# Optimization experiments

Measured on AMD Instinct MI355X. Metric: run time of the kernel, lower is better.

Reference implementation:

```python
"""Two-layer hybrid decoder trunk (parallel gated token mixers, Griffin-style merge).

Per layer i (pre-RMSNorm, plain residual adds):
  h = RMSNorm(x)
  z = h @ W_in                       single combined input projection whose columns are split into
       [conformer GLU value | conformer GLU gate | shortconv B | shortconv C | shortconv V |
        merge gate A | merge gate B]
  branch A (Conformer conv module): GLU -> causal depthwise conv (width 31) -> LayerNorm over
       channels -> swish -> pointwise projection to D_MODEL
  branch B (LFM2-style short conv): B * causal_dwconv_w3(C * V) -> projection to D_MODEL
  merge: sigmoid(gA) * yA + sigmoid(gB) * yB, then one output projection W_o, residual add
  channel mixer: RMSNorm -> up-projection to (gate, value) -> causal depthwise conv (width 3) on
       the gate path -> GELU(gate) * value -> down-projection, residual add
  per-layer embedding: x += sigmoid(RMSNorm(x) @ W_pg) * (p[i] @ W_p)
Final RMSNorm.

Inputs: x (BATCH, SEQ, D_MODEL) f32, p (DEPTH, BATCH, SEQ, PLE_DIM) f32, stacked per-layer weights.
Output: (BATCH, SEQ, D_MODEL).
"""
import jax, jax.numpy as jnp
from jax import lax

D_MODEL = 1024
BATCH = 2
SEQ = 8192
DEPTH = 2

PLE_DIM = 256
D_CONF = D_MODEL // 2
D_SC = D_MODEL // 2
CONF_KERNEL = 31
SC_KERNEL = 3
FFN_KERNEL = 3
D_FF = 2816
EPS = 1e-6

W_IN_COLS = 2 * D_CONF + 3 * D_SC + 2 * D_MODEL


def rmsnorm(x, g):
    xf = x.astype(jnp.float32)
    y = xf * lax.rsqrt(jnp.mean(xf * xf, axis=-1, keepdims=True) + EPS)
    return (y * g.astype(jnp.float32)).astype(x.dtype)


def layernorm(x, g, b):
    xf = x.astype(jnp.float32)
    mu = jnp.mean(xf, axis=-1, keepdims=True)
    var = jnp.mean(jnp.square(xf - mu), axis=-1, keepdims=True)
    y = (xf - mu) * lax.rsqrt(var + EPS)
    return (y * g.astype(jnp.float32) + b.astype(jnp.float32)).astype(x.dtype)


def causal_dwconv(u, w):
    """Causal depthwise conv over positions. u: (B, S, C), w: (K, C); w[K-1] hits position t."""
    k, c = w.shape
    return lax.conv_general_dilated(
        u, w[:, None, :].astype(u.dtype),
        window_strides=(1,), padding=[(k - 1, 0)],
        dimension_numbers=("NWC", "WIO", "NWC"),
        feature_group_count=c)


def setup_inputs(seed: int = 0) -> dict:
    key = jax.random.key(seed)
    ks = jax.random.split(key, 24)
    f32 = jnp.float32

    def dense(k, shape, fan_in):
        return jax.random.normal(k, shape, f32) * (fan_in ** -0.5)

    def gain(k, shape):
        return 1.0 + 0.05 * jax.random.normal(k, shape, f32)

    def small(k, shape):
        return 0.02 * jax.random.normal(k, shape, f32)

    L = DEPTH
    return {
        "x": jax.random.normal(ks[0], (BATCH, SEQ, D_MODEL), f32),
        "p": jax.random.normal(ks[1], (DEPTH, BATCH, SEQ, PLE_DIM), f32),
        "g_mix": gain(ks[2], (L, D_MODEL)),
        "w_in": dense(ks[3], (L, D_MODEL, W_IN_COLS), D_MODEL),
        "b_gate": small(ks[4], (L, 2 * D_MODEL)),
        "conv_a_w": dense(ks[5], (L, CONF_KERNEL, D_CONF), CONF_KERNEL),
        "conv_a_b": small(ks[6], (L, D_CONF)),
        "ln_a_g": gain(ks[7], (L, D_CONF)),
        "ln_a_b": small(ks[8], (L, D_CONF)),
        "w_a_out": dense(ks[9], (L, D_CONF, D_MODEL), D_CONF),
        "conv_b_w": dense(ks[10], (L, SC_KERNEL, D_SC), SC_KERNEL),
        "w_b_out": dense(ks[11], (L, D_SC, D_MODEL), D_SC),
        "w_o": dense(ks[12], (L, D_MODEL, D_MODEL), D_MODEL),
        "g_ffn": gain(ks[13], (L, D_MODEL)),
        "w_up": dense(ks[14], (L, D_MODEL, 2 * D_FF), D_MODEL),
        "conv_f_w": dense(ks[15], (L, FFN_KERNEL, D_FF), FFN_KERNEL),
        "conv_f_b": small(ks[16], (L, D_FF)),
        "w_down": dense(ks[17], (L, D_FF, D_MODEL), D_FF),
        "g_ple": gain(ks[18], (L, D_MODEL)),
        "w_ple": dense(ks[19], (L, PLE_DIM, D_MODEL), PLE_DIM),
        "w_ple_gate": dense(ks[20], (L, D_MODEL, D_MODEL), D_MODEL),
        "g_final": gain(ks[21], (D_MODEL,)),
    }


def reference(x, p, g_mix, w_in, b_gate, conv_a_w, conv_a_b, ln_a_g, ln_a_b, w_a_out,
              conv_b_w, w_b_out, w_o, g_ffn, w_up, conv_f_w, conv_f_b, w_down,
              g_ple, w_ple, w_ple_gate, g_final):
    o1 = D_CONF
    o2 = o1 + D_CONF
    o3 = o2 + D_SC
    o4 = o3 + D_SC
    o5 = o4 + D_SC
    o6 = o5 + D_MODEL
    for i in range(DEPTH):
        h = rmsnorm(x, g_mix[i])
        z = jnp.einsum("bsd,dn->bsn", h, w_in[i])
        a_val, a_gt = z[..., :o1], z[..., o1:o2]
        sc_b, sc_c, sc_v = z[..., o2:o3], z[..., o3:o4], z[..., o4:o5]
        gate_logits = z[..., o5:] + b_gate[i]
        g_a = jax.nn.sigmoid(gate_logits[..., :D_MODEL])
        g_b = jax.nn.sigmoid(gate_logits[..., D_MODEL:])

        a = a_val * jax.nn.sigmoid(a_gt)
        a = causal_dwconv(a, conv_a_w[i]) + conv_a_b[i]
        a = jax.nn.silu(layernorm(a, ln_a_g[i], ln_a_b[i]))
        y_a = jnp.einsum("bsc,cd->bsd", a, w_a_out[i])

        s = sc_b * causal_dwconv(sc_c * sc_v, conv_b_w[i])
        y_b = jnp.einsum("bsc,cd->bsd", s, w_b_out[i])

        x = x + jnp.einsum("bsd,de->bse", g_a * y_a + g_b * y_b, w_o[i])

        h = rmsnorm(x, g_ffn[i])
        u = jnp.einsum("bsd,df->bsf", h, w_up[i])
        f_gate = causal_dwconv(u[..., :D_FF], conv_f_w[i]) + conv_f_b[i]
        f = jax.nn.gelu(f_gate, approximate=True) * u[..., D_FF:]
        x = x + jnp.einsum("bsf,fd->bsd", f, w_down[i])

        pg = jax.nn.sigmoid(jnp.einsum("bsd,de->bse", rmsnorm(x, g_ple[i]), w_ple_gate[i]))
        x = x + pg * jnp.einsum("bsk,kd->bsd", p[i], w_ple[i])

    return rmsnorm(x, g_final)
```

## Files before the change

### kernel.hip

```cpp
#ifndef EMU
#include <hip/hip_runtime.h>
#include <cstdio>
#include <cstdint>
#define HD __host__ __device__ __forceinline__
#else
#include <cstdio>
#include <cstdint>
#include <cmath>
#include <cstring>
#define HD inline
#endif

#ifndef SEQ_LEN
#define SEQ_LEN 8192
#endif
constexpr int BATCH = 2, SEQ = SEQ_LEN, D = 1024, M = BATCH * SEQ;
constexpr int DC = 512, DSC = 512, NIN = 4608, DFF = 2816, NUP = 2 * DFF, PLE = 256, CKA = 31, NLAYER = 2;
constexpr float EPS = 1e-6f;
constexpr int NQ_UP = (M + 61) / 62;
constexpr int NT_UP = (NQ_UP + 3) / 4;

typedef unsigned short bf16_t;
typedef short bf16x8 __attribute__((ext_vector_type(8)));
typedef float f32x4 __attribute__((ext_vector_type(4)));
// ... 268 lines not shown
};

#ifndef EMU
#define PG8_LAS __attribute__((address_space(3)))
#define GAS __attribute__((address_space(1)))
#define LAS __attribute__((address_space(3)))
typedef GAS unsigned gu32;
#define RLX_AGENT __ATOMIC_RELAXED, __HIP_MEMORY_SCOPE_AGENT
#define LDS_WAIT() asm volatile("s_waitcnt lgkmcnt(0)" ::: "memory")
#define VM_WAIT() asm volatile("s_waitcnt vmcnt(0)" ::: "memory")
#ifndef ROR_DPP
#define ROR_DPP 1
#endif
struct ShflDev {
    __device__ __forceinline__ float operator()(float v, int src) const { return __shfl(v, src, 64); }
#if ROR_DPP
    __device__ __forceinline__ float ror1(float v) const { return __builtin_bit_cast(float, __builtin_amdgcn_update_dpp(0, __builtin_bit_cast(int, v), 0x121, 0xf, 0xf, false)); }
    __device__ __forceinline__ float ror2(float v) const { return __builtin_bit_cast(float, __builtin_amdgcn_update_dpp(0, __builtin_bit_cast(int, v), 0x122, 0xf, 0xf, false)); }
#else
    __device__ __forceinline__ float ror1(float v) const { const int l = threadIdx.x & 63; return __shfl(v, (l & 48) | ((l + 15) & 15), 64); }
    __device__ __forceinline__ float ror2(float v) const { const int l = threadIdx.x & 63; return __shfl(v, (l & 48) | ((l + 14) & 15), 64); }
#endif
};

__host__ __device__ __forceinline__ int lds_byte(int r, int c) { const int st = (r >> 4) * 2 + (c >> 5), rr = r & 15, cc = c & 31, ob = rr * 64 + cc * 2; return st * 1024 + (ob ^ (((ob >> 9) & 1) << 5)); }
__host__ __device__ __forceinline__ void stage_rc(int b, int& R, int& C) { const int st = b / 1024, sb = b % 1024, swz = sb ^ (((sb >> 9) & 1) << 5); R = (st >> 1) * 16 + swz / 64; C = (st & 1) * 32 + (swz % 64) / 2; }
__host__ __device__ __forceinline__ int perm32(int rho) { const int n = rho >> 4, i = rho & 15; return 8 * (i >> 2) + 4 * n + (i & 3); }

template <class Epi, class Sched, bool ALIGN_EPI = false, bool SP2 = false, bool ACHUNK = false>
__device__ __forceinline__ void gemm_phase(PG8_LAS unsigned char* lds, const Gemm g, const Sched& S, const Epi& E) {
    int tid_ = threadIdx.x; asm volatile("" : "+v"(tid_));
    const int tid = tid_, wid = __builtin_amdgcn_readfirstlane(tid >> 6), lane = tid & 63, wr = wid >> 2, wc = wid & 3, fr = lane & 15, fq = lane >> 4;
    int K_ = g.K; asm volatile("" : "+s"(K_));
    const int K = K_, nt = K / BK;
    unsigned voffA[2], voffB[2];
#pragma unroll
    for (int i = 0; i < 2; ++i) { int R, C; stage_rc(tid * 16 + i * 8192, R, C); const int Rb = Epi::PERM ? ((R & ~31) + perm32(R & 31)) : R;
        const int Ra = ACHUNK ? ((R >> 6) * 62 + (R & 63)) : R; voffA[i] = (unsigned)(Ra * K + C) * 2u; voffB[i] = (unsigned)(Rb * K + C) * 2u; }
    const size_t kstep = (size_t)(BK * 2);
    const size_t hstepB = (size_t)HALF * K * 2, hstepA = ACHUNK ? (size_t)124 * K * 2 : hstepB;
    const size_t tstepA = 2 * hstepA, tstepB = 2 * hstepB;
    const unsigned ldsw = (unsigned)wid * 1024u;
    const int aoff = lds_byte(wr * 64 + fr, fq * 8), boff = lds_byte(wc * 32 + fr, fq * 8);
#define PG8_SA(b, h) (((b) * 2 + (h)) * HTB)
#define PG8_SB(b, h) ((4 + (b) * 2 + (h)) * HTB)
#define PG8_STAGE(bufoff, gbase, voff) do { _Pragma("unroll") for (int _i = 0; _i < 2; ++_i) \
        __builtin_amdgcn_global_load_lds((const unsigned*)((const char*)(gbase) + (voff)[_i]), (PG8_LAS unsigned*)(lds + (bufoff) + ldsw + _i * 8192), 16, 0, 0); } while (0)
#define PG8_LDA(dst, b, h) do { _Pragma("unroll") for (int m = 0; m < 4; ++m) _Pragma("unroll") for (int k = 0; k < 2; ++k) dst[m][k] = *(const PG8_LAS bf16x8*)(lds + PG8_SA(b, h) + aoff + m * 2048 + k * 1024); } while (0)
#define PG8_LDB(dst, b, h) do { _Pragma("unroll") for (int n = 0; n < 2; ++n) _Pragma("unroll") for (int k = 0; k < 2; ++k) dst[n][k] = *(const PG8_LAS bf16x8*)(lds + PG8_SB(b, h) + boff + n * 2048 + k * 1024); } while (0)
#define PG8_MMA(ai, bj, At, Bt) do { __builtin_amdgcn_s_setprio(1); _Pragma("unroll") for (int m = 0; m < 4; ++m) _Pragma("unroll") for (int n = 0; n < 2; ++n) _Pragma("unroll") for (int k = 0; k < 2; ++k) \
        acc[ai][bj][m][n] = __builtin_amdgcn_mfma_f32_16x16x32_bf16(Bt[n][k], At[m][k], acc[ai][bj][m][n], 0, 0, 0); __builtin_amdgcn_s_setprio(0); } while (0)
#define PG8_WAIT_V(n) asm volatile("s_waitcnt vmcnt(" #n ")" ::: "memory")
#define PG8_WAIT_L(n) asm volatile("s_waitcnt lgkmcnt(" #n ")" ::: "memory")
#define PG8_BAR __builtin_amdgcn_s_barrier()
#define PG8_SCHED __builtin_amdgcn_sched_barrier(0)
    Unit cur, nxt; int ui = 0;
    if (!S.next(0, cur)) return;
    f32x4 acc[2][2][4][2];
#pragma unroll
    for (int a = 0; a < 2; ++a)
#pragma unroll
        for (int b = 0; b < 2; ++b)
#pragma unroll
            for (int m = 0; m < 4; ++m)
#pragma unroll
                for (int n = 0; n < 2; ++n) acc[a][b][m][n] = (f32x4){0.f, 0.f, 0.f, 0.f};
    bf16x8 At[4][2], B0[2][2], B1[2][2];
    const char* cA = (const char*)g.A + (size_t)cur.pm * tstepA; const char* cB = (const char*)g.Bt + (size_t)cur.pn * tstepB;
    S.a_ready(cur);
    if constexpr (SP2) {
        PG8_STAGE(PG8_SB(0, 0), cB, voffB); PG8_STAGE(PG8_SB(0, 1), cB + hstepB, voffB); PG8_STAGE(PG8_SA(0, 0), cA, voffA); PG8_STAGE(PG8_SA(0, 1), cA + hstepA, voffA);
        if (wr == 1) PG8_BAR;
        PG8_WAIT_V(2); PG8_BAR;
        PG8_STAGE(PG8_SB(1, 0), cB + kstep, voffB); PG8_STAGE(PG8_SA(1, 0), cA + kstep, voffA); PG8_STAGE(PG8_SB(1, 1), cB + hstepB + kstep, voffB);
        PG8_WAIT_V(6); PG8_BAR;
    } else {
        PG8_STAGE(PG8_SB(0, 0), cB, voffB); PG8_STAGE(PG8_SA(0, 0), cA, voffA); PG8_STAGE(PG8_SB(0, 1), cB + hstepB, voffB); PG8_STAGE(PG8_SA(0, 1), cA + hstepA, voffA);
        if (wr == 1) PG8_BAR;
        PG8_WAIT_V(4); PG8_BAR;
        PG8_STAGE(PG8_SB(1, 0), cB + kstep, voffB); PG8_STAGE(PG8_SA(1, 0), cA + kstep, voffA); PG8_STAGE(PG8_SB(1, 1), cB + hstepB + kstep, voffB);
        PG8_WAIT_V(6); PG8_BAR;
    }
    for (;;) {
        const bool has_next = S.next(ui + 1, nxt);
        const char* nA = has_next ? (const char*)g.A + (size_t)nxt.pm * tstepA : cA; const char* nB = has_next ? (const char*)g.Bt + (size_t)nxt.pn * tstepB : cB;
        for (int t = 0; t < nt; t += 2) {
            const bool last = (t == nt - 2);
            if constexpr (Epi::HAS_MID) { if (t == Epi::MID_T) E.mid(acc, cur, wr, wc, fr, fq, ShflDev{}); }
            const char* a1 = cA + (size_t)(t + 1) * kstep;
            const char* a2 = last ? nA : cA + (size_t)(t + 2) * kstep; const char* b2 = last ? nB : cB + (size_t)(t + 2) * kstep;
            const char* a3 = a2 + kstep; const char* b3 = b2 + kstep;
            if (last && has_next) S.a_ready(nxt);
            if constexpr (SP2) {
            PG8_LDB(B0, 0, 0); PG8_LDB(B1, 0, 1); PG8_SCHED; PG8_LDA(At, 0, 0); PG8_STAGE(PG8_SA(1, 1), a1 + hstepA, voffA);
            PG8_WAIT_V(8); PG8_WAIT_L(0); PG8_BAR; PG8_MMA(0, 0, At, B0); PG8_MMA(0, 1, At, B1); PG8_BAR; PG8_SCHED;
            PG8_LDA(At, 0, 1); PG8_STAGE(PG8_SB(0, 0), b2, voffB); PG8_STAGE(PG8_SB(0, 1), b2 + hstepB, voffB); PG8_STAGE(PG8_SA(0, 0), a2, voffA);
            PG8_WAIT_V(8); PG8_WAIT_L(0); PG8_BAR; PG8_MMA(1, 0, At, B0); PG8_MMA(1, 1, At, B1); PG8_BAR; PG8_SCHED;
            PG8_LDB(B0, 1, 0); PG8_LDB(B1, 1, 1); PG8_SCHED; PG8_LDA(At, 1, 0); PG8_STAGE(PG8_SA(0, 1), a2 + hstepA, voffA);
            PG8_WAIT_V(8); PG8_WAIT_L(0); PG8_BAR; PG8_MMA(0, 0, At, B0); PG8_MMA(0, 1, At, B1); PG8_BAR; PG8_SCHED;
            PG8_LDA(At, 1, 1); PG8_STAGE(PG8_SB(1, 0), b3, voffB); PG8_STAGE(PG8_SB(1, 1), b3 + hstepB, voffB); PG8_STAGE(PG8_SA(1, 0), a3, voffA);
            PG8_WAIT_V(8); PG8_WAIT_L(0); PG8_BAR; PG8_MMA(1, 0, At, B0); PG8_MMA(1, 1, At, B1); PG8_BAR; PG8_SCHED;
            } else {
            PG8_LDB(B0, 0, 0); PG8_SCHED; PG8_LDA(At, 0, 0); PG8_STAGE(PG8_SA(1, 1), a1 + hstepA, voffA);
            PG8_WAIT_L(8); PG8_BAR; PG8_WAIT_L(0); PG8_MMA(0, 0, At, B0); PG8_BAR; PG8_SCHED;
            PG8_LDB(B1, 0, 1); PG8_STAGE(PG8_SB(0, 0), b2, voffB);
            PG8_BAR; PG8_WAIT_L(0); PG8_MMA(0, 1, At, B1); PG8_BAR;
            PG8_LDA(At, 0, 1); PG8_STAGE(PG8_SA(0, 0), a2, voffA);
            PG8_BAR; PG8_WAIT_L(0); PG8_MMA(1, 0, At, B0); PG8_BAR; PG8_SCHED;
            PG8_STAGE(PG8_SB(0, 1), b2 + hstepB, voffB);
            PG8_WAIT_V(6); PG8_BAR; PG8_MMA(1, 1, At, B1); PG8_BAR;
            PG8_LDB(B0, 1, 0); PG8_SCHED; PG8_LDA(At, 1, 0); PG8_STAGE(PG8_SA(0, 1), a2 + hstepA, voffA);
            PG8_WAIT_L(8); PG8_BAR; PG8_WAIT_L(0); PG8_MMA(0, 0, At, B0); PG8_BAR; PG8_SCHED;
            PG8_LDB(B1, 1, 1); PG8_STAGE(PG8_SB(1, 0), b3, voffB);
            PG8_BAR; PG8_WAIT_L(0); PG8_MMA(0, 1, At, B1); PG8_BAR;
            PG8_LDA(At, 1, 1); PG8_STAGE(PG8_SA(1, 0), a3, voffA);
            PG8_BAR; PG8_WAIT_L(0); PG8_MMA(1, 0, At, B0); PG8_BAR; PG8_SCHED;
            PG8_STAGE(PG8_SB(1, 1), b3 + hstepB, voffB);
            PG8_WAIT_V(6); PG8_BAR; PG8_MMA(1, 1, At, B1); PG8_BAR;
            }
        }
        if constexpr (ALIGN_EPI) { if (wr == 0) PG8_BAR; }
        if constexpr (!Epi::AFTER_DRAIN) { E(acc, cur, wr, wc, fr, fq, ShflDev{}); S.done(cur); }
        if (!has_next) break;
#pragma unroll
        for (int a = 0; a < 2; ++a)
#pragma unroll
            for (int b = 0; b < 2; ++b)
#pragma unroll
                for (int m = 0; m < 4; ++m)
#pragma unroll
                    for (int n = 0; n < 2; ++n) acc[a][b][m][n] = (f32x4){0.f, 0.f, 0.f, 0.f};
        cur = nxt; cA = nA; cB = nB; ++ui;
        if constexpr (ALIGN_EPI) { if (wr == 1) PG8_BAR; }
    }
    PG8_WAIT_V(0);
    if constexpr (!ALIGN_EPI) { if (wr == 0) PG8_BAR; }
    PG8_BAR;
#undef PG8_SA
#undef PG8_SB
#undef PG8_STAGE
#undef PG8_LDA
#undef PG8_LDB
#undef PG8_MMA
#undef PG8_WAIT_V
#undef PG8_WAIT_L
#undef PG8_BAR
#undef PG8_SCHED
}

constexpr int NWAVES = 8;
#ifndef MK_PER_PHASE
#define MK_PER_PHASE 0
#endif
constexpr int N_PHASES = 8 * NLAYER + 1;

constexpr size_t MiB = 1u << 20;
constexpr size_t WS_CTL = 0, CTL_ZERO_BYTES = 64 * 1024;
constexpr size_t WS_SS0 = 1 * MiB, WS_SS1 = 2 * MiB;
constexpr size_t WS_WB = 3 * MiB;
constexpr size_t WB_WIN = 0, WB_WAB = WB_WIN + (size_t)NIN * D, WB_WO = WB_WAB + (size_t)D * D, WB_WUP = WB_WO + (size_t)D * D, WB_WDN = WB_WUP + (size_t)NUP * D,
                 WB_WPG = WB_WDN + (size_t)D * DFF, WB_WPL = WB_WPG + (size_t)D * D, WB_END = WB_WPL + (size_t)D * PLE;
static_assert(WB_END * 2 == 32 * MiB, "weight copies fill 32 MiB");
constexpr size_t WS_PB = 35 * MiB;
constexpr size_t WS_XB = 44 * MiB;
constexpr size_t WS_ACT = 77 * MiB;
constexpr size_t WS_AGLU = WS_ACT, WS_CV = WS_ACT + 16 * MiB, WS_BS = WS_ACT + 32 * MiB, WS_GR = WS_ACT + 48 * MiB, WS_GB = WS_ACT + 80 * MiB,
                 WS_A2S = WS_ACT + 112 * MiB, WS_E = WS_ACT + 144 * MiB, WS_END = WS_ACT + 176 * MiB;
constexpr size_t WS_MG = WS_AGLU;
constexpr size_t WS_F = WS_ACT;
constexpr size_t WS_XB2 = WS_A2S;
static_assert(WS_END <= 256 * MiB && WS_F + (size_t)M * DFF * 2 <= WS_A2S && WS_XB + (size_t)(M + 256) * D * 2 <= WS_ACT, "d_ws map");
constexpr int CW_BAR = 4096;

constexpr int RING_OFF = 0, RING_BYTES = 131072;
constexpr int LDSCTL_OFF = RING_BYTES, MISC_OFF = LDSCTL_OFF + 320;
constexpr int LDS_BYTES = 147456;
static_assert(MISC_OFF + 128 <= LDS_BYTES, "LDS map");

#define XB_TMO      128
#define XB_XCNT(j)  (256  + 64 * (j))
#define XB_XSUB(j)  (1280 + 64 * (j))
#define XB_XGEN(j)  (2304 + 64 * (j))
#define XB_TOP      3328
#define XB_TOPGEN   3392
#define XCD_BAR_WORDS 3456
#define XB_SPIN_CAP (1u << 18)

__device__ __forceinline__ unsigned xb_ld(unsigned* p)              { return __hip_atomic_load(p, __ATOMIC_RELAXED, __HIP_MEMORY_SCOPE_AGENT); }
__device__ __forceinline__ unsigned xb_add(unsigned* p, unsigned v) { return __hip_atomic_fetch_add(p, v, __ATOMIC_RELAXED, __HIP_MEMORY_SCOPE_AGENT); }
__device__ __forceinline__ unsigned xb_xcc_id() { return (unsigned)__builtin_amdgcn_s_getreg((3 << 11) | 20) & 0xFu; }
#define XB_SPIN(cond, bar) do { unsigned _sp = 0; while (cond) { __builtin_amdgcn_s_sleep(1); \
    if ((++_sp & 255u) == 0u) { if (xb_ld(&(bar)[XB_TMO])) break; if (_sp > XB_SPIN_CAP) { atomicAdd(&(bar)[XB_TMO], 1u); break; } } } } while (0)

struct XcdBarrier {
    unsigned* bar; unsigned x;
    volatile LAS unsigned* st;
};

__device__ __forceinline__ XcdBarrier xcd_barrier_post(unsigned* bar, volatile LAS unsigned* st) {
    XcdBarrier b; b.bar = bar; b.x = xb_xcc_id(); b.st = st;
    if (threadIdx.x == 0) (void)xb_add(&bar[XB_XCNT(b.x)], 1u);
    return b;
}
__device__ __forceinline__ void xcd_barrier_complete(unsigned* bar, unsigned x, unsigned& nloc, unsigned& nx) {
    const unsigned G = gridDim.x * gridDim.y * gridDim.z;
    unsigned sum, cnt, mine, sp = 0u;
    for (;;) {
        sum = 0u; cnt = 0u; mine = 0u;
#pragma unroll
        for (unsigned j = 0; j < 16; ++j) { const unsigned c = xb_ld(&bar[XB_XCNT(j)]); sum += c; cnt += (c > 0u) ? 1u : 0u; mine = (j == x) ? c : mine; }
        if (sum == G) break;
        __builtin_amdgcn_s_sleep(1);
        if ((++sp & 255u) == 0u) { if (xb_ld(&bar[XB_TMO])) break; if (sp > XB_SPIN_CAP) { atomicAdd(&bar[XB_TMO], 1u); break; } }
    }
    nloc = mine > 0u ? mine : 1u; nx = cnt > 0u ? cnt : 1u;
}

__device__ __forceinline__ void xcd_barrier(const XcdBarrier& b) {
    asm volatile("s_waitcnt vmcnt(0)" ::: "memory");
    __syncthreads();
    if (threadIdx.x == 0) {
        unsigned* bar = b.bar;
        __builtin_amdgcn_s_waitcnt(0);
        unsigned nloc = b.st[0], nx = b.st[1];
        if (nloc == 0u) { xcd_barrier_complete(bar, b.x, nloc, nx); b.st[0] = nloc; b.st[1] = nx; }
        const unsigned old = xb_add(&bar[XB_XSUB(b.x)], 1u);
        const unsigned gen = old / nloc;
        if (old + 1u == (gen + 1u) * nloc) {
            __builtin_amdgcn_fence(__ATOMIC_RELEASE, "agent");
            asm volatile("s_waitcnt vmcnt(0)" ::: "memory");
            const unsigned og = xb_add(&bar[XB_TOP], 1u);
            const unsigned tg = og / nx;
            if (og + 1u == (tg + 1u) * nx) xb_add(&bar[XB_TOPGEN], 1u);
            else XB_SPIN(xb_ld(&bar[XB_TOPGEN]) == tg, bar);
            __builtin_amdgcn_fence(__ATOMIC_ACQUIRE, "agent");
            xb_add(&bar[XB_XGEN(b.x)], 1u);
            asm volatile("s_waitcnt vmcnt(0)" ::: "memory");
        } else {
            XB_SPIN(xb_ld(&bar[XB_XGEN(b.x)]) == gen, bar);
            __builtin_amdgcn_fence(__ATOMIC_ACQUIRE, "agent");
            asm volatile("s_waitcnt vmcnt(0)" ::: "memory");
        }
    }
    __syncthreads();
}

struct Frame {
    LAS unsigned char* lds;
    volatile LAS unsigned* MISC;
    gu32* ctl;
    int tid, lane, wave;
    int vcu, G;
    float* out; unsigned char* ws;
};
__device__ __forceinline__ float wave_sum(float v) {
#pragma unroll
    for (int o = 1; o < 64; o <<= 1) v += __shfl_xor(v, o, 64);
    return v;
}

__device__ __forceinline__ void cv_item(const float* W, int N, const float* gk, bf16_t* WT, int ldt, int kofs, int drow, int kb, int nb, LAS float* scr, int lane) {
    const int k0 = 64 * kb, n0 = 32 * nb;
#pragma unroll 8
    for (int i = 0; i < 32; ++i) { const int kk = 2 * i + (lane >> 5); float v = W[(size_t)(k0 + kk) * N + n0 + (lane & 31)]; if (gk) v *= gk[k0 + kk]; scr[kk * 33 + (lane & 31)] = v; }
    LDS_WAIT(); asm volatile("" ::: "memory");
    const int c = lane & 7;
#pragma unroll
    for (int j = 0; j < 4; ++j) { const int n = (lane >> 3) + 8 * j; const LAS float* s = scr + (8 * c) * 33 + n;
        u32x4 o; o.x = pk2(s[0 * 33], s[1 * 33]); o.y = pk2(s[2 * 33], s[3 * 33]); o.z = pk2(s[4 * 33], s[5 * 33]); o.w = pk2(s[6 * 33], s[7 * 33]);
        *(GAS u32x4*)(WT + (size_t)(drow + n) * ldt + kofs + k0 + 8 * c) = o; }
    LDS_WAIT(); asm volatile("" ::: "memory");
}
struct CvPtrs { const float *x, *p, *g_mix, *w_in, *w_a, *w_b, *w_o, *g_ffn, *w_up, *w_dn, *g_ple, *w_pl, *w_pg; };
__device__ __forceinline__ void cv_phase(Frame& F, int layer, const CvPtrs& P) {
    LAS float* scr = (LAS float*)(F.lds + RING_OFF + F.wave * 16384);
    const int gw = F.vcu * NWAVES + F.wave, NGW = F.G * NWAVES;
    bf16_t* WB = (bf16_t*)(F.ws + WS_WB);
    const float* w_in = P.w_in + (size_t)layer * D * NIN;      const float* g_mix = P.g_mix + layer * D;
    const float* w_a = P.w_a + (size_t)layer * DC * D;          const float* w_b = P.w_b + (size_t)layer * DSC * D;
    const float* w_o = P.w_o + (size_t)layer * D * D;           const float* g_ffn = P.g_ffn + layer * D;
    const float* w_up = P.w_up + (size_t)layer * D * NUP;       const float* w_dn = P.w_dn + (size_t)layer * DFF * D;
    const float* g_ple = P.g_ple + layer * D;                   const float* w_pl = P.w_pl + (size_t)layer * PLE * D;
    const float* w_pg = P.w_pg + (size_t)layer * D * D;
    constexpr int I_IN = (D / 64) * (NIN / 32), I_A = (DC / 64) * (D / 32), I_O = (D / 64) * (D / 32), I_UP = (D / 64) * (NUP / 32), I_DN = (DFF / 64) * (D / 32), I_PL = (PLE / 64) * (D / 32);
    constexpr int NITEMS = I_IN + 2 * I_A + I_O + I_UP + I_DN + I_O + I_PL;
    for (int it = gw; it < NITEMS; it += NGW) {
        int r = it;
        if (r < I_IN) { const int nblk = NIN / 32, kb = r / nblk, nb = r % nblk; cv_item(w_in, NIN, g_mix, WB + WB_WIN, D, 0, win_dst(32 * nb), kb, nb, scr, F.lane); continue; } r -= I_IN;
        if (r < I_A)  { const int nblk = D / 32, kb = r / nblk, nb = r % nblk; cv_item(w_a, D, nullptr, WB + WB_WAB, D, 0, 32 * nb, kb, nb, scr, F.lane); continue; } r -= I_A;
        if (r < I_A)  { const int nblk = D / 32, kb = r / nblk, nb = r % nblk; cv_item(w_b, D, nullptr, WB + WB_WAB, D, DC, 32 * nb, kb, nb, scr, F.lane); continue; } r -= I_A;
        if (r < I_O)  { const int nblk = D / 32, kb = r / nblk, nb = r % nblk; cv_item(w_o, D, nullptr, WB + WB_WO, D, 0, 32 * nb, kb, nb, scr, F.lane); continue; } r -= I_O;
        if (r < I_UP) { const int nblk = NUP / 32, kb = r / nblk, nb = r % nblk; cv_item(w_up, NUP, g_ffn, WB + WB_WUP, D, 0, wup_dst(32 * nb), kb, nb, scr, F.lane); continue; } r -= I_UP;
        if (r < I_DN) { const int nblk = D / 32, kb = r / nblk, nb = r % nblk; cv_item(w_dn, D, nullptr, WB + WB_WDN, DFF, 0, 32 * nb, kb, nb, scr, F.lane); continue; } r -= I_DN;
        if (r < I_O)  { const int nblk = D / 32, kb = r / nblk, nb = r % nblk; cv_item(w_pg, D, g_ple, WB + WB_WPG, D, 0, 32 * nb, kb, nb, scr, F.lane); continue; } r -= I_O;
        { const int nblk = D / 32, kb = r / nblk, nb = r % nblk; cv_item(w_pl, D, nullptr, WB + WB_WPL, PLE, 0, 32 * nb, kb, nb, scr, F.lane); }
    }
    { const GAS f32x4* src = (const GAS f32x4*)(P.p + (size_t)layer * M * PLE); GAS u32x2* dst = (GAS u32x2*)(F.ws + WS_PB);
      const int gt = F.vcu * (NWAVES * 64) + F.tid, NT = F.G * NWAVES * 64;
      for (int i = gt; i < M * PLE / 4; i += NT) dst[i] = pk4(src[i]); }
    if (layer == 0) {
        for (int m = gw; m < M; m += NGW) {
            const GAS f32x4* xr = (const GAS f32x4*)(P.x + (size_t)m * D) + F.lane; GAS u32x2* o8 = (GAS u32x2*)(F.ws + WS_XB + (size_t)m * D * 2) + F.lane;
            float s = 0.f;
#pragma unroll
            for (int j = 0; j < 4; ++j) { const f32x4 v = xr[64 * j]; s += (v[0] * v[0] + v[1] * v[1]) + (v[2] * v[2] + v[3] * v[3]); o8[64 * j] = pk4(v); }
            s = wave_sum(s);
            if (F.lane < 16) ((GAS float*)(F.ws + WS_SS0))[(size_t)m * 16 + F.lane] = F.lane == 0 ? s : 0.f;
        }
    }
}

constexpr int CO_R = 16;
template <int S> struct CoStep {
    static __device__ __forceinline__ void run(f32x2 (&acc)[CO_R], const f32x2 (&w)[CKA], const GAS unsigned* src, int g0, int t0, int cw) {
        const int ts = t0 - (CKA - 1) + S; const bool ok = ts >= 0;
        const unsigned wd = src[(size_t)(ok ? g0 - (CKA - 1) + S : g0) * (DC / 2) + cw];
        f32x2 a; a.x = ok ? bf_lo(wd) : 0.f; a.y = ok ? bf_hi(wd) : 0.f;
#pragma unroll
        for (int r = 0; r < CO_R; ++r) { constexpr int dummy = 0; (void)dummy; const int k = S - r; if (k >= 0 && k < CKA) acc[r] += w[k] * a; }
        CoStep<S + 1>::run(acc, w, src, g0, t0, cw);
    }
};
template <> struct CoStep<CO_R + CKA - 1> { static __device__ __forceinline__ void run(f32x2 (&)[CO_R], const f32x2 (&)[CKA], const GAS unsigned*, int, int, int) {} };
__device__ __forceinline__ void co_phase(Frame& F, int layer, const float* cwa_, const float* cba_, const float* lng_, const float* lnb_, const float* cwb_) {
    const int grp = F.tid >> 8, wv = (F.tid >> 6) & 3, c0 = wv * 128 + F.lane * 2;
    const float* cwa = cwa_ + (size_t)layer * CKA * DC; const float* cba = cba_ + layer * DC; const float* lng = lng_ + layer * DC; const float* lnb = lnb_ + layer * DC;
    const float* cwb = cwb_ + (size_t)layer * 3 * DSC;
    const GAS unsigned* AGLU = (const GAS unsigned*)(F.ws + WS_AGLU); const GAS unsigned* CVp = (const GAS unsigned*)(F.ws + WS_CV); const GAS unsigned* BSp = (const GAS unsigned*)(F.ws + WS_BS);
    GAS unsigned* A2S = (GAS unsigned*)(F.ws + WS_A2S);
    LAS f32x2* part = (LAS f32x2*)(F.lds + RING_OFF) + grp * (CO_R * 4);
    f32x2 w[CKA];
#pragma unroll
    for (int k = 0; k < CKA; ++k) w[k] = *(const f32x2*)(cwa + k * DC + c0);
    const f32x2 bias = *(const f32x2*)(cba + c0), lg = *(const f32x2*)(lng + c0), lb = *(const f32x2*)(lnb + c0);
    const f32x2 wb0 = *(const f32x2*)(cwb + c0), wb1 = *(const f32x2*)(cwb + DSC + c0), wb2 = *(const f32x2*)(cwb + 2 * DSC + c0);
    constexpr int NITEM = M / CO_R;
    const int ngrp = 2 * F.G;
    for (int it0 = 0; it0 < NITEM; it0 += ngrp) {
        const int it = it0 + F.vcu * 2 + grp; const bool live = it < NITEM;
        const int g0 = (live ? it : 0) * CO_R, t0 = g0 % SEQ;
        f32x2 acc[CO_R];
#pragma unroll
        for (int r = 0; r < CO_R; ++r) acc[r] = bias;
        CoStep<0>::run(acc, w, AGLU, g0, t0, c0 >> 1);
#pragma unroll
        for (int r = 0; r < CO_R; ++r) {
            float s1 = acc[r].x + acc[r].y, s2 = acc[r].x * acc[r].x + acc[r].y * acc[r].y;
            s1 = wave_sum(s1); s2 = wave_sum(s2);
            if (F.lane == 0) part[r * 4 + wv] = (f32x2){s1, s2};
        }
        __syncthreads();
#pragma unroll
        for (int r = 0; r < CO_R; ++r) {
            const f32x2 p0 = part[r * 4 + 0], p1 = part[r * 4 + 1], p2 = part[r * 4 + 2], p3 = part[r * 4 + 3];
            const float mean = ((p0.x + p1.x) + (p2.x + p3.x)) * (1.0f / DC), ex2 = ((p0.y + p1.y) + (p2.y + p3.y)) * (1.0f / DC);
            const float var = fmaxf(ex2 - mean * mean, 0.f), rstd = frsq(var + EPS);
            float y0 = (acc[r].x - mean) * rstd * lg.x + lb.x, y1 = (acc[r].y - mean) * rstd * lg.y + lb.y;
            y0 = y0 * sigm(y0); y1 = y1 * sigm(y1);
            if (live) A2S[(size_t)(g0 + r) * (D / 2) + (c0 >> 1)] = pk2(y0, y1);
        }
        {
            f32x2 c2 = {0.f, 0.f}, c1 = {0.f, 0.f};
            if (t0 >= 2) { const unsigned wd = CVp[(size_t)(g0 - 2) * (DSC / 2) + (c0 >> 1)]; c2 = (f32x2){bf_lo(wd), bf_hi(wd)}; }
            if (t0 >= 1) { const unsigned wd = CVp[(size_t)(g0 - 1) * (DSC / 2) + (c0 >> 1)]; c1 = (f32x2){bf_lo(wd), bf_hi(wd)}; }
#pragma unroll 8
            for (int r = 0; r < CO_R; ++r) {
                const unsigned wc_ = CVp[(size_t)(g0 + r) * (DSC / 2) + (c0 >> 1)], wb_ = BSp[(size_t)(g0 + r) * (DSC / 2) + (c0 >> 1)];
                const f32x2 c = {bf_lo(wc_), bf_hi(wc_)}, b = {bf_lo(wb_), bf_hi(wb_)};
                const f32x2 o = b * (wb0 * c2 + wb1 * c1 + wb2 * c);
                if (live) A2S[(size_t)(g0 + r) * (D / 2) + (DC >> 1) + (c0 >> 1)] = pk2(o.x, o.y);
                c2 = c1; c1 = c;
            }
        }
        __syncthreads();
    }
}

__device__ __forceinline__ void final_phase(Frame& F, const float* g_final) {
    const int gw = F.vcu * NWAVES + F.wave, NGW = F.G * NWAVES;
    const float* SS = (const float*)(F.ws + ((NLAYER & 1) ? WS_SS1 : WS_SS0));
    const f32x4* gf = (const f32x4*)g_final + F.lane;
    f32x4 gv[4];
#pragma unroll
    for (int j = 0; j < 4; ++j) gv[j] = gf[64 * j];
    for (int m = gw; m < M; m += NGW) {
        const float rs = row_rs(SS, m);
        const GAS u32x2* xr = (const GAS u32x2*)(F.ws + WS_XB2 + (size_t)m * D * 2) + F.lane; GAS f32x4* orow = (GAS f32x4*)(F.out + (size_t)m * D) + F.lane;
#pragma unroll
        for (int j = 0; j < 4; ++j) orow[64 * j] = unpk4(xr[64 * j]) * rs * gv[j];
    }
}

struct Args { const float* in[22]; float* out; unsigned char* ws; int ph_lo, ph_hi, li, pad; };
__global__ void __launch_bounds__(NWAVES * 64, 2) fwd_kernel(Args args) {
    extern __shared__ __attribute__((aligned(16))) unsigned char lds[];
    Frame F;
    F.lds = (LAS unsigned char*)lds;
    F.MISC = (volatile LAS unsigned*)(F.lds + MISC_OFF);
    F.tid = threadIdx.x; F.lane = F.tid & 63; F.wave = __builtin_amdgcn_readfirstlane(F.tid >> 6);
    F.G = gridDim.x; { const int bx = blockIdx.x; F.vcu = (F.G % 8 == 0) ? (bx % 8) * (F.G / 8) + bx / 8 : bx; }
    unsigned char* ws = args.ws; F.ws = ws; F.out = args.out;
    F.ctl = (gu32*)(ws + WS_CTL);
    for (int u = F.tid; u < (LDS_BYTES - LDSCTL_OFF) / 4; u += NWAVES * 64) ((LAS unsigned*)(F.lds + LDSCTL_OFF))[u] = 0u;
    __syncthreads();
    XcdBarrier bar; bar.bar = (unsigned*)(F.ctl + CW_BAR); bar.x = 0; bar.st = nullptr;
    if (!MK_PER_PHASE) bar = xcd_barrier_post((unsigned*)(F.ctl + CW_BAR), F.MISC + 8);

    bf16_t* WB = (bf16_t*)(ws + WS_WB);
    const int lo = args.ph_lo, hi = args.ph_hi;
#ifndef DUP_MASK
#define DUP_MASK 0u
#endif
    const int qlo = lo + __builtin_popcount((unsigned)DUP_MASK & ((1u << lo) - 1u)), qhi = hi + __builtin_popcount((unsigned)DUP_MASK & ((1u << hi) - 1u));
    for (int q = qlo; q < qhi; ++q) {
        int p = 0; while (p + 1 + __builtin_popcount((unsigned)DUP_MASK & ((1u << (p + 1)) - 1u)) <= q) ++p;
        const int layer = p >> 3, k = p & 7;
        { int tv = threadIdx.x; asm volatile("" : "+v"(tv)); F.tid = tv; F.lane = tv & 63; F.wave = __builtin_amdgcn_readfirstlane(tv >> 6); }
        float* SSa = (float*)(ws + ((layer & 1) ? WS_SS1 : WS_SS0));
        float* SSb = (float*)(ws + ((layer & 1) ? WS_SS0 : WS_SS1));
#ifndef PHMASK
#define PHMASK 0x1ff
#endif
        if (p == N_PHASES - 1) { if (PHMASK & 0x100) final_phase(F, args.in[21]); }
        else if (k == 0) { if (PHMASK & 1) { const CvPtrs P{args.in[0], args.in[1], args.in[2], args.in[3], args.in[9], args.in[11], args.in[12], args.in[13], args.in[14], args.in[17], args.in[18], args.in[19], args.in[20]}; cv_phase(F, layer, P); } }
        else if (k == 1) { if (PHMASK & 2) {
#ifndef NO_EG
            {
                Gemm g{(const bf16_t*)(ws + WS_PB), WB + WB_WPL, PLE}; StaticOrder S; S.init(M / BM, D / BM, F.G, (int)blockIdx.x);
                EpiE E{(bf16_t*)(ws + WS_E)};
                gemm_phase<EpiE, StaticOrder, false, true, false>(F.lds + RING_OFF, g, S, E);
            }
#endif
#ifndef NO_IN
            {
                Gemm g{layer == 0 ? (const bf16_t*)(ws + WS_XB) : (const bf16_t*)F.out, WB + WB_WIN, D};   StaticOrder S; S.init(M / BM, NIN / BM, F.G, (int)blockIdx.x);
                EpiIn E{SSa, args.in[4] + (size_t)layer * 2 * D, (bf16_t*)(ws + WS_AGLU), (bf16_t*)(ws + WS_CV), (bf16_t*)(ws + WS_BS), (bf16_t*)(ws + WS_GR), (bf16_t*)(ws + WS_GB)};
                gemm_phase<EpiIn, StaticOrder, true, true, false>(F.lds + RING_OFF, g, S, E);
            }
#endif
        } }
        else if (k == 2) { if (PHMASK & 4) co_phase(F, layer, args.in[5], args.in[6], args.in[7], args.in[8], args.in[10]); }
        else if (k == 3) { if (PHMASK & 8) {
            Gemm g{(const bf16_t*)(ws + WS_A2S), WB + WB_WAB, D}; StaticOrder S; S.init(M / BM, D / BM, F.G, (int)blockIdx.x);
            EpiMerge E{(const bf16_t*)(ws + WS_GR), (const bf16_t*)(ws + WS_GB), (bf16_t*)(ws + WS_MG)};
            gemm_phase<EpiMerge, StaticOrder, false, true, false>(F.lds + RING_OFF, g, S, E);
        } }
        else if (k == 4) { if (PHMASK & 16) {
            Gemm g{(const bf16_t*)(ws + WS_MG), WB + WB_WO, D}; StaticOrder S; S.init(M / BM, D / BM, F.G, (int)blockIdx.x);
            EpiRes<0> E{layer == 0 ? (const bf16_t*)(ws + WS_XB) : (const bf16_t*)F.out, (bf16_t*)(ws + WS_XB), SSb, nullptr, nullptr};
            gemm_phase<EpiRes<0>, StaticOrder, false, true, false>(F.lds + RING_OFF, g, S, E);
        } }
        else if (k == 5) { if (PHMASK & 32) {
            Gemm g{(const bf16_t*)(ws + WS_XB) - 2 * D, WB + WB_WUP, D}; StaticOrder S; S.init(NT_UP, NUP / BM, F.G, (int)blockIdx.x);
            EpiUp E{SSb, args.in[15] + (size_t)layer * 3 * DFF, args.in[16] + (size_t)layer * DFF, (bf16_t*)(ws + WS_F)};
            gemm_phase<EpiUp, StaticOrder, true, true, true>(F.lds + RING_OFF, g, S, E);
        } }
        else if (k == 6) { if (PHMASK & 64) {
            Gemm g{(const bf16_t*)(ws + WS_F), WB + WB_WDN, DFF}; StaticOrder S; S.init(M / BM, D / BM, F.G, (int)blockIdx.x);
            EpiRes<0> E{(const bf16_t*)(ws + WS_XB), (bf16_t*)(ws + WS_XB), SSa, nullptr, nullptr};
            gemm_phase<EpiRes<0>, StaticOrder, false, true, false>(F.lds + RING_OFF, g, S, E);
        } }
        else { if (PHMASK & 128) {
            Gemm g{(const bf16_t*)(ws + WS_XB), WB + WB_WPG, D}; StaticOrder S; S.init(M / BM, D / BM, F.G, (int)blockIdx.x);
            EpiRes<1> E{(const bf16_t*)(ws + WS_XB), layer == NLAYER - 1 ? (bf16_t*)(ws + WS_XB2) : (bf16_t*)F.out, SSb, SSa, (const bf16_t*)(ws + WS_E)};
            gemm_phase<EpiRes<1>, StaticOrder, false, true, false>(F.lds + RING_OFF, g, S, E);
        } }
        if (q + 1 < qhi) xcd_barrier(bar);
    }
}

extern "C" void kernel_launch(void* const* d_in, const int* in_sizes, int n_in, void* d_out, int out_size, void* d_ws, size_t ws_size, hipStream_t stream) {
    static int grid = 0;
    if (grid == 0) {
        if (n_in != 22 || in_sizes[0] != M * D || out_size != M * D || ws_size < WS_END) { fprintf(stderr, "kernel_launch: built for 22 inputs, x and out of %d floats, >= %zu bytes of workspace; got n_in %d, in0 %d, out %d, ws %zu; nothing launched\n", M * D, (size_t)WS_END, n_in, n_in > 0 ? in_sizes[0] : -1, out_size, ws_size); grid = -1; return; }
        int dev = 0, cus = 0, per_cu = 0;
        if (hipGetDevice(&dev) != hipSuccess || hipDeviceGetAttribute(&cus, hipDeviceAttributeMultiprocessorCount, dev) != hipSuccess) { fprintf(stderr, "kernel_launch: hipGetDevice / hipDeviceGetAttribute failed; nothing launched\n"); grid = -1; return; }
        if (hipFuncSetAttribute((const void*)fwd_kernel, hipFuncAttributeMaxDynamicSharedMemorySize, LDS_BYTES) != hipSuccess) { fprintf(stderr, "kernel_launch: hipFuncSetAttribute failed\n"); grid = -1; return; }
        if (hipOccupancyMaxActiveBlocksPerMultiprocessor(&per_cu, (const void*)fwd_kernel, NWAVES * 64, LDS_BYTES) != hipSuccess || per_cu < 1)
            fprintf(stderr, "kernel_launch: note: the occupancy query reports %d workgroups per CU\n", per_cu);
        (void)hipGetLastError();
        grid = cus;
    }
    if (grid < 0) return;
    if (hipMemsetAsync((char*)d_ws + WS_CTL, 0, CTL_ZERO_BYTES, stream) != hipSuccess) { fprintf(stderr, "kernel_launch: hipMemsetAsync of the control words failed; nothing launched\n"); return; }
    Args a{};
    for (int i = 0; i < 22; ++i) a.in[i] = (const float*)d_in[i];
    a.out = (float*)d_out; a.ws = (unsigned char*)d_ws;
    const int nl = MK_PER_PHASE ? N_PHASES : 1;
    for (int li = 0; li < nl; ++li) {
        a.ph_lo = MK_PER_PHASE ? li : 0; a.ph_hi = MK_PER_PHASE ? li + 1 : N_PHASES; a.li = li;
        hipLaunchKernelGGL(fwd_kernel, dim3(grid), dim3(NWAVES * 64), LDS_BYTES, stream, a);
        const hipError_t le = hipPeekAtLastError();
        if (le != hipSuccess) { fprintf(stderr, "kernel_launch: launch %d failed: %s (grid %d x %d threads, %d B LDS)\n", li, hipGetErrorName(le), grid, NWAVES * 64, LDS_BYTES); break; }
    }
}
#endif
```

Baseline: 1.517 ms.

## Convert both layers' weights in one upfront phase and overlap PLE cast with conv

Merges the per-layer weight-conversion phases into one phase that converts both layers' weights up front, storing layer 1's bf16 copies in the output buffer, which removes one grid-wide phase barrier. The next layer's PLE input cast moves into the conv phase's tail. Weight conversion loads and the x cast are vectorized with more loads in flight, and the LayerNorm partial sums use a transpose-style shuffle reduction. The cost is reusing d_out as scratch, which is valid only while it is free before the final phase, and a more complex phase index mapping.

```diff
diff --git a/kernel.hip b/kernel.hip
--- a/kernel.hip
+++ b/kernel.hip
@@ -444,7 +444,7 @@
 #ifndef MK_PER_PHASE
 #define MK_PER_PHASE 0
 #endif
-constexpr int N_PHASES = 8 * NLAYER + 1;
+constexpr int N_PHASES = 7 * NLAYER + 2;
 
 constexpr size_t MiB = 1u << 20;
 constexpr size_t WS_CTL = 0, CTL_ZERO_BYTES = 64 * 1024;
@@ -462,6 +462,8 @@
 constexpr size_t WS_F = WS_ACT;
 constexpr size_t WS_XB2 = WS_A2S;
 static_assert(WS_END <= 256 * MiB && WS_F + (size_t)M * DFF * 2 <= WS_A2S && WS_XB + (size_t)(M + 256) * D * 2 <= WS_ACT, "d_ws map");
+constexpr size_t OUT_XB2 = 0, OUT_WB1 = 32 * MiB;
+static_assert(NLAYER == 2, "one layer's weight copies live in d_ws, the other's in d_out");
 constexpr int CW_BAR = 4096;
 
 constexpr int RING_OFF = 0, RING_BYTES = 131072;
@@ -552,9 +554,12 @@
 }
 
 __device__ __forceinline__ void cv_item(const float* W, int N, const float* gk, bf16_t* WT, int ldt, int kofs, int drow, int kb, int nb, LAS float* scr, int lane) {
-    const int k0 = 64 * kb, n0 = 32 * nb;
-#pragma unroll 8
-    for (int i = 0; i < 32; ++i) { const int kk = 2 * i + (lane >> 5); float v = W[(size_t)(k0 + kk) * N + n0 + (lane & 31)]; if (gk) v *= gk[k0 + kk]; scr[kk * 33 + (lane & 31)] = v; }
+    const int k0 = 64 * kb, n0 = 32 * nb, kq = lane >> 3, n4 = (lane & 7) * 4;
+    f32x4 v[8]; float sc[8];
+#pragma unroll
+    for (int i = 0; i < 8; ++i) { v[i] = *(const GAS f32x4*)(W + (size_t)(k0 + 8 * i + kq) * N + n0 + n4); sc[i] = gk ? gk[k0 + 8 * i + kq] : 1.0f; }
+#pragma unroll
+    for (int i = 0; i < 8; ++i) { LAS float* d = scr + (8 * i + kq) * 33 + n4; const f32x4 t = v[i] * sc[i]; d[0] = t[0]; d[1] = t[1]; d[2] = t[2]; d[3] = t[3]; }
     LDS_WAIT(); asm volatile("" ::: "memory");
     const int c = lane & 7;
 #pragma unroll
@@ -564,40 +569,48 @@
     LDS_WAIT(); asm volatile("" ::: "memory");
 }
 struct CvPtrs { const float *x, *p, *g_mix, *w_in, *w_a, *w_b, *w_o, *g_ffn, *w_up, *w_dn, *g_ple, *w_pl, *w_pg; };
-__device__ __forceinline__ void cv_phase(Frame& F, int layer, const CvPtrs& P) {
+__device__ __forceinline__ void cv_p(Frame& F, int layer, const float* p) {
+    const GAS f32x4* src = (const GAS f32x4*)(p + (size_t)layer * M * PLE); GAS u32x2* dst = (GAS u32x2*)(F.ws + WS_PB);
+    const int gt = F.vcu * (NWAVES * 64) + F.tid, NT = F.G * NWAVES * 64;
+    for (int i = gt; i < M * PLE / 4; i += 4 * NT) {
+        f32x4 v[4];
+#pragma unroll
+        for (int j = 0; j < 4; ++j) { const int ii = i + j * NT; v[j] = src[ii < M * PLE / 4 ? ii : i]; }
+#pragma unroll
+        for (int j = 0; j < 4; ++j) { const int ii = i + j * NT; if (ii < M * PLE / 4) dst[ii] = pk4(v[j]); }
+    }
+}
+__device__ __forceinline__ void cv_phase(Frame& F, const CvPtrs& P) {
     LAS float* scr = (LAS float*)(F.lds + RING_OFF + F.wave * 16384);
     const int gw = F.vcu * NWAVES + F.wave, NGW = F.G * NWAVES;
-    bf16_t* WB = (bf16_t*)(F.ws + WS_WB);
-    const float* w_in = P.w_in + (size_t)layer * D * NIN;      const float* g_mix = P.g_mix + layer * D;
-    const float* w_a = P.w_a + (size_t)layer * DC * D;          const float* w_b = P.w_b + (size_t)layer * DSC * D;
-    const float* w_o = P.w_o + (size_t)layer * D * D;           const float* g_ffn = P.g_ffn + layer * D;
-    const float* w_up = P.w_up + (size_t)layer * D * NUP;       const float* w_dn = P.w_dn + (size_t)layer * DFF * D;
-    const float* g_ple = P.g_ple + layer * D;                   const float* w_pl = P.w_pl + (size_t)layer * PLE * D;
-    const float* w_pg = P.w_pg + (size_t)layer * D * D;
     constexpr int I_IN = (D / 64) * (NIN / 32), I_A = (DC / 64) * (D / 32), I_O = (D / 64) * (D / 32), I_UP = (D / 64) * (NUP / 32), I_DN = (DFF / 64) * (D / 32), I_PL = (PLE / 64) * (D / 32);
     constexpr int NITEMS = I_IN + 2 * I_A + I_O + I_UP + I_DN + I_O + I_PL;
-    for (int it = gw; it < NITEMS; it += NGW) {
-        int r = it;
-        if (r < I_IN) { const int nblk = NIN / 32, kb = r / nblk, nb = r % nblk; cv_item(w_in, NIN, g_mix, WB + WB_WIN, D, 0, win_dst(32 * nb), kb, nb, scr, F.lane); continue; } r -= I_IN;
-        if (r < I_A)  { const int nblk = D / 32, kb = r / nblk, nb = r % nblk; cv_item(w_a, D, nullptr, WB + WB_WAB, D, 0, 32 * nb, kb, nb, scr, F.lane); continue; } r -= I_A;
-        if (r < I_A)  { const int nblk = D / 32, kb = r / nblk, nb = r % nblk; cv_item(w_b, D, nullptr, WB + WB_WAB, D, DC, 32 * nb, kb, nb, scr, F.lane); continue; } r -= I_A;
-        if (r < I_O)  { const int nblk = D / 32, kb = r / nblk, nb = r % nblk; cv_item(w_o, D, nullptr, WB + WB_WO, D, 0, 32 * nb, kb, nb, scr, F.lane); continue; } r -= I_O;
-        if (r < I_UP) { const int nblk = NUP / 32, kb = r / nblk, nb = r % nblk; cv_item(w_up, NUP, g_ffn, WB + WB_WUP, D, 0, wup_dst(32 * nb), kb, nb, scr, F.lane); continue; } r -= I_UP;
-        if (r < I_DN) { const int nblk = D / 32, kb = r / nblk, nb = r % nblk; cv_item(w_dn, D, nullptr, WB + WB_WDN, DFF, 0, 32 * nb, kb, nb, scr, F.lane); continue; } r -= I_DN;
-        if (r < I_O)  { const int nblk = D / 32, kb = r / nblk, nb = r % nblk; cv_item(w_pg, D, g_ple, WB + WB_WPG, D, 0, 32 * nb, kb, nb, scr, F.lane); continue; } r -= I_O;
-        { const int nblk = D / 32, kb = r / nblk, nb = r % nblk; cv_item(w_pl, D, nullptr, WB + WB_WPL, PLE, 0, 32 * nb, kb, nb, scr, F.lane); }
-    }
-    { const GAS f32x4* src = (const GAS f32x4*)(P.p + (size_t)layer * M * PLE); GAS u32x2* dst = (GAS u32x2*)(F.ws + WS_PB);
-      const int gt = F.vcu * (NWAVES * 64) + F.tid, NT = F.G * NWAVES * 64;
-      for (int i = gt; i < M * PLE / 4; i += NT) dst[i] = pk4(src[i]); }
-    if (layer == 0) {
-        for (int m = gw; m < M; m += NGW) {
-            const GAS f32x4* xr = (const GAS f32x4*)(P.x + (size_t)m * D) + F.lane; GAS u32x2* o8 = (GAS u32x2*)(F.ws + WS_XB + (size_t)m * D * 2) + F.lane;
-            float s = 0.f;
-#pragma unroll
-            for (int j = 0; j < 4; ++j) { const f32x4 v = xr[64 * j]; s += (v[0] * v[0] + v[1] * v[1]) + (v[2] * v[2] + v[3] * v[3]); o8[64 * j] = pk4(v); }
+    for (int it = gw; it < NLAYER * NITEMS; it += NGW) {
+        const int layer = it / NITEMS; int r = it % NITEMS;
+        bf16_t* WB = layer == 0 ? (bf16_t*)(F.ws + WS_WB) : (bf16_t*)((unsigned char*)F.out + OUT_WB1);
+        if (r < I_IN) { const int nblk = NIN / 32, kb = r / nblk, nb = r % nblk; cv_item(P.w_in + (size_t)layer * D * NIN, NIN, P.g_mix + layer * D, WB + WB_WIN, D, 0, win_dst(32 * nb), kb, nb, scr, F.lane); continue; } r -= I_IN;
+        if (r < I_A)  { const int nblk = D / 32, kb = r / nblk, nb = r % nblk; cv_item(P.w_a + (size_t)layer * DC * D, D, nullptr, WB + WB_WAB, D, 0, 32 * nb, kb, nb, scr, F.lane); continue; } r -= I_A;
+        if (r < I_A)  { const int nblk = D / 32, kb = r / nblk, nb = r % nblk; cv_item(P.w_b + (size_t)layer * DSC * D, D, nullptr, WB + WB_WAB, D, DC, 32 * nb, kb, nb, scr, F.lane); continue; } r -= I_A;
+        if (r < I_O)  { const int nblk = D / 32, kb = r / nblk, nb = r % nblk; cv_item(P.w_o + (size_t)layer * D * D, D, nullptr, WB + WB_WO, D, 0, 32 * nb, kb, nb, scr, F.lane); continue; } r -= I_O;
+        if (r < I_UP) { const int nblk = NUP / 32, kb = r / nblk, nb = r % nblk; cv_item(P.w_up + (size_t)layer * D * NUP, NUP, P.g_ffn + layer * D, WB + WB_WUP, D, 0, wup_dst(32 * nb), kb, nb, scr, F.lane); continue; } r -= I_UP;
+        if (r < I_DN) { const int nblk = D / 32, kb = r / nblk, nb = r % nblk; cv_item(P.w_dn + (size_t)layer * DFF * D, D, nullptr, WB + WB_WDN, DFF, 0, 32 * nb, kb, nb, scr, F.lane); continue; } r -= I_DN;
+        if (r < I_O)  { const int nblk = D / 32, kb = r / nblk, nb = r % nblk; cv_item(P.w_pg + (size_t)layer * D * D, D, P.g_ple + layer * D, WB + WB_WPG, D, 0, 32 * nb, kb, nb, scr, F.lane); continue; } r -= I_O;
+        { const int nblk = D / 32, kb = r / nblk, nb = r % nblk; cv_item(P.w_pl + (size_t)layer * PLE * D, D, nullptr, WB + WB_WPL, PLE, 0, 32 * nb, kb, nb, scr, F.lane); }
+    }
+    cv_p(F, 0, P.p);
+    for (int m0 = gw * 4; m0 < M; m0 += NGW * 4) {
+        f32x4 v[4][4];
+#pragma unroll
+        for (int r = 0; r < 4; ++r)
+#pragma unroll
+            for (int j = 0; j < 4; ++j) v[r][j] = ((const GAS f32x4*)(P.x + (size_t)(m0 + r) * D) + F.lane)[64 * j];
+#pragma unroll
+        for (int r = 0; r < 4; ++r) {
+            GAS u32x2* o8 = (GAS u32x2*)(F.ws + WS_XB + (size_t)(m0 + r) * D * 2) + F.lane; float s = 0.f;
+#pragma unroll
+            for (int j = 0; j < 4; ++j) { const f32x4 t = v[r][j]; s += (t[0] * t[0] + t[1] * t[1]) + (t[2] * t[2] + t[3] * t[3]); o8[64 * j] = pk4(t); }
             s = wave_sum(s);
-            if (F.lane < 16) ((GAS float*)(F.ws + WS_SS0))[(size_t)m * 16 + F.lane] = F.lane == 0 ? s : 0.f;
+            if (F.lane < 16) ((GAS float*)(F.ws + WS_SS0))[(size_t)(m0 + r) * 16 + F.lane] = F.lane == 0 ? s : 0.f;
         }
     }
 }
@@ -614,7 +627,7 @@
     }
 };
 template <> struct CoStep<CO_R + CKA - 1> { static __device__ __forceinline__ void run(f32x2 (&)[CO_R], const f32x2 (&)[CKA], const GAS unsigned*, int, int, int) {} };
-__device__ __forceinline__ void co_phase(Frame& F, int layer, const float* cwa_, const float* cba_, const float* lng_, const float* lnb_, const float* cwb_) {
+__device__ __forceinline__ void co_phase(Frame& F, int layer, const float* cwa_, const float* cba_, const float* lng_, const float* lnb_, const float* cwb_, const float* p_) {
     const int grp = F.tid >> 8, wv = (F.tid >> 6) & 3, c0 = wv * 128 + F.lane * 2;
     const float* cwa = cwa_ + (size_t)layer * CKA * DC; const float* cba = cba_ + layer * DC; const float* lng = lng_ + layer * DC; const float* lnb = lnb_ + layer * DC;
     const float* cwb = cwb_ + (size_t)layer * 3 * DSC;
@@ -635,11 +648,19 @@
 #pragma unroll
         for (int r = 0; r < CO_R; ++r) acc[r] = bias;
         CoStep<0>::run(acc, w, AGLU, g0, t0, c0 >> 1);
-#pragma unroll
-        for (int r = 0; r < CO_R; ++r) {
-            float s1 = acc[r].x + acc[r].y, s2 = acc[r].x * acc[r].x + acc[r].y * acc[r].y;
-            s1 = wave_sum(s1); s2 = wave_sum(s2);
-            if (F.lane == 0) part[r * 4 + wv] = (f32x2){s1, s2};
+        {
+            float vals[2 * CO_R];
+#pragma unroll
+            for (int r = 0; r < CO_R; ++r) { vals[r] = acc[r].x + acc[r].y; vals[CO_R + r] = acc[r].x * acc[r].x + acc[r].y * acc[r].y; }
+#pragma unroll
+            for (int half = CO_R, bit = 32; half >= 1; half >>= 1, bit >>= 1) {
+                const bool up = (F.lane & bit) != 0;
+#pragma unroll
+                for (int i = 0; i < half; ++i) { const float send = up ? vals[i] : vals[i + half], keep = up ? vals[i + half] : vals[i]; vals[i] = keep + __shfl_xor(send, bit, 64); }
+            }
+            const float tot = vals[0] + __shfl_xor(vals[0], 1, 64);
+            const int idx = (F.lane >> 1) & 31;
+            if ((F.lane & 1) == 0) ((LAS float*)part)[((idx & (CO_R - 1)) * 4 + wv) * 2 + (idx >> 4)] = tot;
         }
         __syncthreads();
 #pragma unroll
@@ -665,7 +686,7 @@
             }
         }
         __syncthreads();
-    }
+    }    if (layer + 1 < NLAYER) cv_p(F, layer + 1, p_);
 }
 
 __device__ __forceinline__ void final_phase(Frame& F, const float* g_final) {
@@ -698,7 +719,6 @@
     XcdBarrier bar; bar.bar = (unsigned*)(F.ctl + CW_BAR); bar.x = 0; bar.st = nullptr;
     if (!MK_PER_PHASE) bar = xcd_barrier_post((unsigned*)(F.ctl + CW_BAR), F.MISC + 8);
 
-    bf16_t* WB = (bf16_t*)(ws + WS_WB);
     const int lo = args.ph_lo, hi = args.ph_hi;
 #ifndef DUP_MASK
 #define DUP_MASK 0u
@@ -706,15 +726,16 @@
     const int qlo = lo + __builtin_popcount((unsigned)DUP_MASK & ((1u << lo) - 1u)), qhi = hi + __builtin_popcount((unsigned)DUP_MASK & ((1u << hi) - 1u));
     for (int q = qlo; q < qhi; ++q) {
         int p = 0; while (p + 1 + __builtin_popcount((unsigned)DUP_MASK & ((1u << (p + 1)) - 1u)) <= q) ++p;
-        const int layer = p >> 3, k = p & 7;
+        const int layer = p == 0 ? 0 : (p - 1) / 7, k = p == 0 ? 0 : (p - 1) % 7 + 1;
         { int tv = threadIdx.x; asm volatile("" : "+v"(tv)); F.tid = tv; F.lane = tv & 63; F.wave = __builtin_amdgcn_readfirstlane(tv >> 6); }
+        const bf16_t* WB = layer == 0 ? (const bf16_t*)(ws + WS_WB) : (const bf16_t*)((unsigned char*)F.out + OUT_WB1);
         float* SSa = (float*)(ws + ((layer & 1) ? WS_SS1 : WS_SS0));
         float* SSb = (float*)(ws + ((layer & 1) ? WS_SS0 : WS_SS1));
 #ifndef PHMASK
 #define PHMASK 0x1ff
 #endif
         if (p == N_PHASES - 1) { if (PHMASK & 0x100) final_phase(F, args.in[21]); }
-        else if (k == 0) { if (PHMASK & 1) { const CvPtrs P{args.in[0], args.in[1], args.in[2], args.in[3], args.in[9], args.in[11], args.in[12], args.in[13], args.in[14], args.in[17], args.in[18], args.in[19], args.in[20]}; cv_phase(F, layer, P); } }
+        else if (k == 0) { if (PHMASK & 1) { const CvPtrs P{args.in[0], args.in[1], args.in[2], args.in[3], args.in[9], args.in[11], args.in[12], args.in[13], args.in[14], args.in[17], args.in[18], args.in[19], args.in[20]}; cv_phase(F, P); } }
         else if (k == 1) { if (PHMASK & 2) {
 #ifndef NO_EG
             {
@@ -731,7 +752,7 @@
             }
 #endif
         } }
-        else if (k == 2) { if (PHMASK & 4) co_phase(F, layer, args.in[5], args.in[6], args.in[7], args.in[8], args.in[10]); }
+        else if (k == 2) { if (PHMASK & 4) co_phase(F, layer, args.in[5], args.in[6], args.in[7], args.in[8], args.in[10], args.in[1]); }
         else if (k == 3) { if (PHMASK & 8) {
             Gemm g{(const bf16_t*)(ws + WS_A2S), WB + WB_WAB, D}; StaticOrder S; S.init(M / BM, D / BM, F.G, (int)blockIdx.x);
             EpiMerge E{(const bf16_t*)(ws + WS_GR), (const bf16_t*)(ws + WS_GB), (bf16_t*)(ws + WS_MG)};
```

Result: faster. 1.438 ms (-5.2%).
